# Kernel optimization log

Measured on AMD Instinct MI355X. Metric: run time of the kernel, lower is better.

Reference implementation:

```python
import math
import numpy as np
import jax
import jax.numpy as jnp
from jax import lax

D_MODEL = 1024
BATCH = 2
SEQ = 8192
DEPTH = 2

CTX_LEN = 256
GRID_W = 64
N_EVEN = (DEPTH + 1) // 2
N_ODD = DEPTH // 2

SSD_HEADS = 16
SSD_HEAD_DIM = 64
SSD_WIDTH = SSD_HEADS * SSD_HEAD_DIM
SSD_GROUPS = 2
SSD_STATE = 128
SSD_CHUNK = 128
CONV_K = 5
CONV_CH = SSD_WIDTH + 2 * SSD_GROUPS * SSD_STATE

GLA_HEADS = 4
GLA_KEY_DIM = 128
GLA_VAL_DIM = 256
GLA_K = GLA_HEADS * GLA_KEY_DIM
GLA_V = GLA_HEADS * GLA_VAL_DIM
GLA_RANK = 16
GLA_GATE_NORMALIZER = 16.0
GLA_CHUNK = 64

E_SPLITS = (SSD_WIDTH, CONV_CH, 2 * SSD_HEADS, GLA_K, GLA_K, GLA_V, GLA_V, 2 * GLA_RANK)
E_IN = SSD_WIDTH + CONV_CH + 2 * SSD_HEADS + 2 * GLA_K + 2 * GLA_V + 2 * GLA_RANK
E_MIX = SSD_WIDTH + GLA_V

ATT_HEADS = 16
ATT_KV_HEADS = 4
ATT_GROUP = ATT_HEADS // ATT_KV_HEADS
ATT_HEAD_DIM = 128
ATT_W = ATT_HEADS * ATT_HEAD_DIM
ATT_KV_W = ATT_KV_HEADS * ATT_HEAD_DIM
WINDOW = 128
ATT_BLOCK = 128
ROPE_BASE = 10000.0
ROPE_FREQS = ATT_HEAD_DIM // 4
O_IN = 2 * ATT_KV_W + 2 * ATT_W
NORM_EPS = 1e-6


def rms_norm(t, g):
    tf = t.astype(jnp.float32)
    y = tf * lax.rsqrt(jnp.mean(tf * tf, axis=-1, keepdims=True) + NORM_EPS)
    return (y * g.astype(jnp.float32)).astype(t.dtype)


def split_cols(t, sizes):
    idx = np.cumsum(np.array(sizes))[:-1].tolist()
    return jnp.split(t, idx, axis=-1)


def _flip(t):
    return jnp.flip(t, axis=1)


def adaln(cvec, w, b):
    mod = (jnp.dot(jax.nn.silu(cvec), w) + b)[:, None, :]
    return jnp.split(mod, 3, axis=-1)


def centered_dwconv(t, w, b):
    half = (w.shape[0] - 1) // 2
    out = lax.conv_general_dilated(t, w.astype(t.dtype)[:, None, :], window_strides=(1,), padding=[(half, half)],
                                   dimension_numbers=('NWC', 'WIO', 'NWC'), feature_group_count=t.shape[-1])
    return out + b.astype(t.dtype)


def ssd_scan(xs, dt, a, bm, cm, init):
    bsz, seq, _, hd = xs.shape
    T = SSD_CHUNK
    nc = seq // T
    G, R, N = SSD_GROUPS, SSD_HEADS // SSD_GROUPS, SSD_STATE
    xdt = (xs * dt[..., None]).reshape(bsz, nc, T, G, R, hd)
    cs = jnp.cumsum((dt * a).reshape(bsz, nc, T, G, R), axis=2)
    bm = bm.reshape(bsz, nc, T, G, N)
    cm = cm.reshape(bsz, nc, T, G, N)
    incl = jnp.tril(jnp.ones((T, T), bool))[:, :, None, None]
    seg = jnp.exp(jnp.where(incl, cs[:, :, :, None] - cs[:, :, None, :], -jnp.inf))
    cb = jnp.einsum('bcign,bcjgn->bcijg', cm, bm)
    y_diag = jnp.einsum('bcijg,bcijgr,bcjgrp->bcigrp', cb, seg, xdt)
    u = jnp.einsum('bctgn,bctgr,bctgrp->bcgrpn', bm, jnp.exp(cs[:, :, -1:] - cs), xdt)
    chunk_decay = jnp.exp(cs[:, :, -1])

    def step(state, inp):
        d, uc = inp
        return d[..., None, None] * state + uc, state

    final, starts = lax.scan(step, init, (jnp.moveaxis(chunk_decay, 1, 0), jnp.moveaxis(u, 1, 0)))
    starts = jnp.moveaxis(starts, 0, 1)
    y_off = jnp.einsum('bcign,bcigr,bcgrpn->bcigrp', cm, jnp.exp(cs), starts)
    return (y_diag + y_off).reshape(bsz, seq, SSD_HEADS, hd), final


def ssd_mixer(z, xbc, dt_raw, conv_w, conv_b, dt_bias, a_log, d_skip, norm_g, init):
    bsz, seq, _ = z.shape
    xbc = jax.nn.silu(centered_dwconv(xbc, conv_w, conv_b))
    xs, bm, cm = split_cols(xbc, (SSD_WIDTH, SSD_GROUPS * SSD_STATE, SSD_GROUPS * SSD_STATE))
    xs = xs.reshape(bsz, seq, SSD_HEADS, SSD_HEAD_DIM)
    bm = bm.reshape(bsz, seq, SSD_GROUPS, SSD_STATE)
    cm = cm.reshape(bsz, seq, SSD_GROUPS, SSD_STATE)
    dt = jax.nn.softplus(dt_raw.reshape(bsz, seq, 2, SSD_HEADS) + dt_bias.astype(jnp.float32))
    a = -jnp.exp(a_log.astype(jnp.float32))
    y_f, fin_f = ssd_scan(xs, dt[:, :, 0], a[0], bm, cm, init[0])
    y_b, fin_b = ssd_scan(_flip(xs), _flip(dt[:, :, 1]), a[1], _flip(bm), _flip(cm), init[1])
    y = y_f + _flip(y_b) + d_skip.astype(jnp.float32)[:, None] * xs
    gsz = SSD_WIDTH // SSD_GROUPS
    y = y.reshape(bsz, seq, SSD_GROUPS, gsz) * jax.nn.silu(z).reshape(bsz, seq, SSD_GROUPS, gsz)
    y = rms_norm(y, norm_g.reshape(SSD_GROUPS, gsz))
    return y.reshape(bsz, seq, SSD_WIDTH), (fin_f, fin_b)


def gla_scan(q, k, v, lg, init):
    bsz, seq, nh, dk = q.shape
    dv = v.shape[-1]
    T = GLA_CHUNK
    nc = seq // T
    q = q.reshape(bsz, nc, T, nh, dk) * (dk ** -0.5)
    k = k.reshape(bsz, nc, T, nh, dk)
    v = v.reshape(bsz, nc, T, nh, dv)
    cs = jnp.cumsum(lg.reshape(bsz, nc, T, nh, dk), axis=2)
    q_dec = q * jnp.exp(cs)
    att = jnp.einsum('bcihd,bcjhd->bchij', q_dec, k * jnp.exp(-cs))
    att = jnp.where(jnp.tril(jnp.ones((T, T), bool)), att, 0.0)
    o_intra = jnp.einsum('bchij,bcjhe->bcihe', att, v)
    u = jnp.einsum('bcthd,bcthe->bchde', k * jnp.exp(cs[:, :, -1:] - cs), v)
    chunk_decay = jnp.exp(cs[:, :, -1])

    def step(state, inp):
        d, uc = inp
        return d[..., None] * state + uc, state

    final, starts = lax.scan(step, init, (jnp.moveaxis(chunk_decay, 1, 0), jnp.moveaxis(u, 1, 0)))
    starts = jnp.moveaxis(starts, 0, 1)
    o_inter = jnp.einsum('bcthd,bchde->bcthe', q_dec, starts)
    return (o_intra + o_inter).reshape(bsz, seq, nh, dv), final


def gla_mixer(q, k, v, g, g_lr, gate_w, gate_b, norm_g, init):
    bsz, seq, _ = q.shape
    lr = g_lr.reshape(bsz, seq, 2, GLA_RANK)
    logits = jnp.einsum('bldr,drk->bldk', lr, gate_w.astype(jnp.float32)) + gate_b.astype(jnp.float32)
    lg = (jax.nn.log_sigmoid(logits) / GLA_GATE_NORMALIZER).reshape(bsz, seq, 2, GLA_HEADS, GLA_KEY_DIM)
    qh = q.reshape(bsz, seq, GLA_HEADS, GLA_KEY_DIM)
    kh = k.reshape(bsz, seq, GLA_HEADS, GLA_KEY_DIM)
    vh = v.reshape(bsz, seq, GLA_HEADS, GLA_VAL_DIM)
    o_f, fin_f = gla_scan(qh, kh, vh, lg[:, :, 0], init[0])
    o_b, fin_b = gla_scan(_flip(qh), _flip(kh), _flip(vh), _flip(lg[:, :, 1]), init[1])
    o = rms_norm(o_f + _flip(o_b), norm_g.reshape(GLA_HEADS, GLA_VAL_DIM)).reshape(bsz, seq, GLA_V)
    return o * jax.nn.silu(g), (fin_f, fin_b)


def even_layer(x, xc, c, c_ctx, norm_g, mod_w, mod_b, w_in, conv_w, conv_b, dt_bias, a_log, d_skip,
               ssd_norm, gla_gate_w, gla_gate_b, gla_norm, w_out, update_ctx):
    f32 = jnp.float32

    def branch_inputs(stream, cvec):
        shift, scale, gate = adaln(cvec, mod_w, mod_b)
        h = rms_norm(stream, norm_g) * (1 + scale) + shift
        return [p.astype(f32) for p in split_cols(jnp.dot(h, w_in), E_SPLITS)], gate

    def mixers(parts, ssd_init, gla_init):
        z, xbc, dt_raw, q, k, v, g, g_lr = parts
        y_ssd, ssd_fin = ssd_mixer(z, xbc, dt_raw, conv_w, conv_b, dt_bias, a_log, d_skip, ssd_norm, ssd_init)
        y_gla, gla_fin = gla_mixer(q, k, v, g, g_lr, gla_gate_w, gla_gate_b, gla_norm, gla_init)
        return jnp.concatenate([y_ssd, y_gla], axis=-1), ssd_fin, gla_fin

    bsz = x.shape[0]
    ssd0 = jnp.zeros((bsz, SSD_GROUPS, SSD_HEADS // SSD_GROUPS, SSD_HEAD_DIM, SSD_STATE), f32)
    gla0 = jnp.zeros((bsz, GLA_HEADS, GLA_KEY_DIM, GLA_VAL_DIM), f32)
    ctx_parts, ctx_gate = branch_inputs(xc, c_ctx[None])
    y_c, ssd_fin, gla_fin = mixers(ctx_parts, (ssd0, ssd0), (gla0, gla0))
    lat_parts, lat_gate = branch_inputs(x, c)
    y, _, _ = mixers(lat_parts, ssd_fin, gla_fin)
    x = x + (lat_gate * jnp.dot(y, w_out)).astype(x.dtype)
    if update_ctx:
        xc = xc + (ctx_gate * jnp.dot(y_c, w_out)).astype(xc.dtype)
    return x, xc


def axial_rope_tables(seq):
    rows = seq // GRID_W
    row = jnp.repeat(jnp.arange(rows, dtype=jnp.float32), GRID_W)
    col = jnp.tile(jnp.arange(GRID_W, dtype=jnp.float32), rows)
    inv = 1.0 / (ROPE_BASE ** (jnp.arange(ROPE_FREQS, dtype=jnp.float32) / ROPE_FREQS))
    ang = jnp.stack([row[:, None] * inv, col[:, None] * inv], axis=1)
    return jnp.cos(ang), jnp.sin(ang)


def apply_axial_rope(t, cos, sin):
    bsz, seq, nh, dh = t.shape
    t = t.reshape(bsz, seq, nh, 2, 2, ROPE_FREQS)
    t1, t2 = t[..., 0, :], t[..., 1, :]
    cs = cos[None, :, None]
    sn = sin[None, :, None]
    return jnp.stack([t1 * cs - t2 * sn, t2 * cs + t1 * sn], axis=-2).reshape(bsz, seq, nh, dh)


def _heads(t, n):
    return t.reshape(t.shape[0], t.shape[1], n, ATT_HEAD_DIM)


def band_blocks(t, nb):
    tp = jnp.pad(t, ((0, 0), (ATT_BLOCK, ATT_BLOCK), (0, 0), (0, 0)))
    tp = tp.reshape(t.shape[0], nb + 2, ATT_BLOCK, t.shape[2], t.shape[3])
    return jnp.concatenate([tp[:, :-2], tp[:, 1:-1], tp[:, 2:]], axis=2)


def band_mask(nb, seq):
    qpos = jnp.arange(nb)[:, None] * ATT_BLOCK + jnp.arange(ATT_BLOCK)[None]
    kpos = (jnp.arange(nb)[:, None] - 1) * ATT_BLOCK + jnp.arange(3 * ATT_BLOCK)[None]
    inside = (kpos >= 0) & (kpos < seq)
    return (jnp.abs(qpos[:, :, None] - kpos[:, None, :]) <= WINDOW) & inside[:, None, :]


def attend_with_sink(qb, key_sets, sink):
    scores = []
    for k, _, mask in key_sets:
        spec = 'bnqhgd,bnkhd->bnhgqk' if k.ndim == 5 else 'bnqhgd,bkhd->bnhgqk'
        s = jnp.einsum(spec, qb, k)
        if mask is not None:
            s = jnp.where(mask[None, :, None, None], s, -jnp.inf)
        scores.append(s)
    sink_l = sink.reshape(ATT_KV_HEADS, ATT_GROUP)[None, None, :, :, None, None]
    m = sink_l
    for s in scores:
        m = jnp.maximum(m, jnp.max(s, axis=-1, keepdims=True))
    denom = jnp.exp(sink_l - m)[..., 0]
    out = 0.0
    for s, (_, v, _) in zip(scores, key_sets):
        p = jnp.exp(s - m)
        denom = denom + jnp.sum(p, axis=-1)
        spec = 'bnhgqk,bnkhd->bnqhgd' if v.ndim == 5 else 'bnhgqk,bkhd->bnqhgd'
        out = out + jnp.einsum(spec, p, v)
    return out / jnp.moveaxis(denom, -1, 2)[..., None]


def odd_layer(x, xc, c, c_ctx, norm_g, mod_w, mod_b, w_in, q_norm, k_norm, sink, w_out, update_ctx):
    f32 = jnp.float32
    bsz, seq, _ = x.shape
    n_ctx = xc.shape[1]
    scale = ATT_HEAD_DIM ** -0.5
# ... rest of the reference not shown
```

## Files before the change

kernel.hip:

```cpp
#include <hip/hip_runtime.h>
#include <hip/hip_cooperative_groups.h>
#include <stdint.h>
#include <math.h>
#include <cstdio>
namespace cg = cooperative_groups;
#ifndef PROBE_MASK
#define PROBE_MASK 0u
#endif

typedef unsigned short bf16_t;
#define DEV __device__ __forceinline__

DEV float bf2f(bf16_t v) { return __uint_as_float(((unsigned)v) << 16); }
typedef float f32x2_t __attribute__((ext_vector_type(2))); typedef __bf16 bf16x2_t __attribute__((ext_vector_type(2)));
DEV unsigned pk2(float lo, float hi) { const f32x2_t v = {lo, hi}; const bf16x2_t b = __builtin_convertvector(v, bf16x2_t); return __builtin_bit_cast(unsigned, b); }
DEV bf16_t f2bf(float f) { return (bf16_t)(pk2(f, 0.f) & 0xffffu); }
DEV float fexp(float x) { return __builtin_amdgcn_exp2f(x * 1.4426950408889634f); }
DEV float siluf(float x) { return x / (1.f + fexp(-x)); }
DEV float silu_fast(float x) { return x * __builtin_amdgcn_rcpf(1.f + fexp(-x)); }
DEV float softplusf(float x) { return x > 20.f ? x : log1pf(fexp(x)); }
DEV float logsigmoidf(float x) { return fminf(x, 0.f) - log1pf(fexp(-fabsf(x))); }

constexpr int D = 1024, NB = 2, SEQ = 8192, CTXL = 256;
constexpr int ML = NB * SEQ;
// ... 245 lines not shown
#undef PG8_BAR
#undef PG8_SCHED
}
}
#define LAS __attribute__((address_space(3)))
typedef unsigned v4u __attribute__((ext_vector_type(4)));
typedef float f32x4 __attribute__((ext_vector_type(4)));
typedef short bf16x8 __attribute__((ext_vector_type(8)));
#define LDS_WAIT() asm volatile("s_waitcnt lgkmcnt(0)" ::: "memory")
constexpr int NWAVES = 8;
constexpr int LDS_BYTES = 147456;
constexpr int MISC_OFF = 147456 - 128;

struct Params { const float* in[26]; float* out; unsigned char* ws; int ph_lo, ph_hi, rep, pad; };

DEV float wave_sum(float v) {
#pragma unroll
  for (int o = 1; o < 64; o <<= 1) v += __shfl_xor(v, o);
  return v;
}

DEV int w1_dest_row(int n) {
  if (n < 1024) return n;
  if (n < 2560) return 2048 + (n - 1024);
  if (n < 2592) return 5632 + (n - 2560);
  if (n < 3104) return 3584 + (n - 2592);
  if (n < 3616) return 4096 + (n - 3104);
  if (n < 4640) return 4608 + (n - 3616);
  if (n < 5664) return 1024 + (n - 4640);
  return n;
// ... 130 lines not shown
  }
}
typedef short s16x4 __attribute__((ext_vector_type(4)));
DEV s16x4 tr_read(const LAS bf16_t* p) { return __builtin_bit_cast(s16x4, __builtin_amdgcn_ds_read_tr16_b64_v4i16((LAS s16x4*)p)); }
DEV void attn_phase(bf16_t* Q1, const bf16_t* K1, const bf16_t* V1, const bf16_t* G1, const float* sink, const float* qn, const float* kn, LAS unsigned char* lds, bool wr) {
  constexpr int KP = 136, VP = 144;
  LAS bf16_t* Ks = (LAS bf16_t*)lds;
  LAS bf16_t* Vs = (LAS bf16_t*)(lds + 2 * 64 * KP * 2);
  LAS float* dsc = (LAS float*)(lds + 2 * 64 * KP * 2 + 2 * 64 * VP * 2);
  const int tid = threadIdx.x, lane = tid & 63, wid = tid >> 6, r = lane & 15, Qd = lane >> 4;
  float mb;
  { float a = fmaxf(fabsf(qn[lane]), fabsf(qn[64 + lane])), b = fmaxf(fabsf(kn[lane]), fabsf(kn[64 + lane]));
#pragma unroll
    for (int o = 1; o < 64; o <<= 1) { a = fmaxf(a, __shfl_xor(a, o)); b = fmaxf(b, __shfl_xor(b, o)); }
    mb = a * b * 11.313708498984761f * 1.4426950408889634f; }
  for (int task = blockIdx.x; task < 1024; task += gridDim.x) {
    const int b = task >> 9, kvh = (task >> 7) & 3, qt = task & 127;
    const int hq = kvh * 4 + (wid >> 1), qoff = (wid & 1) * 32;
    const size_t qrow0 = (size_t)b * SEQ + qt * 64 + qoff;
    bf16x8 qf[2][4];
#pragma unroll
    for (int m = 0; m < 2; ++m)
#pragma unroll
      for (int ks = 0; ks < 4; ++ks) qf[m][ks] = *(const bf16x8*)(Q1 + (qrow0 + 16 * m + r) * 2048 + hq * 128 + ks * 32 + 8 * Qd);
    const int tlo = (2 - qt) > 0 ? (2 - qt) : 0, thi = (129 - qt) < 4 ? (129 - qt) : 4, nband = thi - tlo + 1, ntile = nband + 4;
    const int skey = tid >> 4, sch = tid & 15;
    v4u kreg[2], vreg[2];
#define TILE_ROW0(i) ((i) < nband ? (size_t)b * SEQ + (size_t)(qt - 2 + tlo + (i)) * 64 : (size_t)ML + b * CTXL + ((i) - nband) * 64)
#define LOAD_TILE(i) do { const size_t r0_ = TILE_ROW0(i); _Pragma("unroll") for (int h_ = 0; h_ < 2; ++h_) { const size_t go_ = (r0_ + skey + 32 * h_) * 512 + kvh * 128 + sch * 8; kreg[h_] = *(const v4u*)(K1 + go_); vreg[h_] = *(const v4u*)(V1 + go_); } } while (0)
#define STORE_TILE(buf) do { _Pragma("unroll") for (int h_ = 0; h_ < 2; ++h_) { *(LAS v4u*)(Ks + (buf) * 64 * KP + (skey + 32 * h_) * KP + sch * 8) = kreg[h_]; *(LAS v4u*)(Vs + (buf) * 64 * VP + (skey + 32 * h_) * VP + sch * 8) = vreg[h_]; } } while (0)
    LOAD_TILE(0);
// ... 116 lines not shown
#pragma unroll
      for (int u = 0; u < 16; ++u) { run += dtv[u] * a; v[u] = run; }
      float off = 0.f;
#pragma unroll
      for (int sgi = 0; sgi < 7; ++sgi) { const float tot = __shfl(run, cl + 8 * sgi); off += (sgi < seg) ? tot : 0.f; }
#pragma unroll
      for (int u = 0; u < 16; ++u) { const int s = seg * 16 + u, t = dir ? 127 - s : s; const size_t row = (size_t)gc * 128 + t; SDT[row * 32 + col] = dtv[u]; SCS[row * 32 + col] = v[u] + off; }
      if (seg == 7) SDEC[(gc * 16 + h) * 2 + dir] = fexp(run + off);
    }
  }
}
DEV void ssd_u_phase(const bf16_t* XC, const float* SDT, const float* SCS, bf16_t* ST, LAS unsigned char* lds) {
  constexpr int XP = 272, BP = 144;
  LAS bf16_t* Xs = (LAS bf16_t*)lds; LAS bf16_t* Bs = (LAS bf16_t*)(lds + 128 * XP * 2); LAS float* wtab = (LAS float*)(lds + 128 * XP * 2 + 128 * BP * 2);
  const int tid = threadIdx.x, lane = tid & 63, wid = tid >> 6, r = lane & 15, Qd = lane >> 4, hl = wid >> 1, dir = wid & 1;
  for (int task = blockIdx.x; task < NCH * 4; task += gridDim.x) {
    const int gc = task >> 2, g = (task >> 1) & 1, hh = task & 1; const size_t r0 = (size_t)gc * 128; const int h0 = g * 8 + hh * 4;
    __syncthreads();
#pragma unroll
    for (int i = 0; i < 8; ++i) { const int cid = tid + 512 * i, row = cid >> 5, ch = cid & 31; *(LAS v4u*)(Xs + row * XP + ch * 8) = *(const v4u*)(XC + (r0 + row) * 1536 + h0 * 64 + ch * 8); }
#pragma unroll
    for (int i = 0; i < 4; ++i) { const int cid = tid + 512 * i, row = cid >> 4, ch = cid & 15; *(LAS v4u*)(Bs + row * BP + ch * 8) = *(const v4u*)(XC + (r0 + row) * 1536 + 1024 + g * 128 + ch * 8); }
#pragma unroll
    for (int i = 0; i < 2; ++i) { const int e = tid + 512 * i, combo = e >> 7, t = e & 127, col = (combo & 1) * 16 + h0 + (combo >> 1);
      const float cs_end = SCS[(r0 + ((combo & 1) ? 0 : 127)) * 32 + col]; wtab[e] = fexp(cs_end - SCS[(r0 + t) * 32 + col]) * SDT[(r0 + t) * 32 + col]; }
    __syncthreads();
    const LAS float* wt = wtab + wid * 128;
    bf16_t* Sp = ST + ((((size_t)gc * 16 + h0 + hl) * 2 + dir) * 64) * 128;
#pragma unroll 1
    for (int pp = 0; pp < 2; ++pp) {
      f32x4 acc[8][2];
#pragma unroll
      for (int nt = 0; nt < 8; ++nt) { acc[nt][0] = (f32x4){0.f, 0.f, 0.f, 0.f}; acc[nt][1] = (f32x4){0.f, 0.f, 0.f, 0.f}; }
#pragma unroll 1
      for (int k = 0; k < 4; ++k) {
        const f32x4 wlo = *(const LAS f32x4*)(wt + 32 * k + 4 * Qd), whi = *(const LAS f32x4*)(wt + 32 * k + 16 + 4 * Qd);
        bf16x8 xf[2];
#pragma unroll
        for (int pt = 0; pt < 2; ++pt) {
          const s16x4 lo = tr_read(Xs + (32 * k + 4 * Qd + (r >> 2)) * XP + hl * 64 + 32 * pp + 16 * pt + 4 * (r & 3));
// ... 39 lines not shown
}
DEV bf16x8 scale_frag(bf16x8 f, float s) {
  bf16x8 o;
#pragma unroll
  for (int e = 0; e < 8; e += 2) { const unsigned w = pk2(bf2f((bf16_t)f[e]) * s, bf2f((bf16_t)f[e + 1]) * s); o[e] = (short)(w & 0xffff); o[e + 1] = (short)(w >> 16); }
  return o;
}
DEV void ssd_y_phase(const bf16_t* XC, const float* SDT, const float* SCS, const bf16_t* ST, const float* d_skip, bf16_t* Y0, float* SSQ, LAS unsigned char* lds, bool wr) {
  constexpr int XP = 272, BP = 136, SP = 72;
  LAS bf16_t* Xs = (LAS bf16_t*)lds; LAS bf16_t* Bs = (LAS bf16_t*)(lds + 128 * XP * 2);
  LAS float* tab = (LAS float*)(lds + 128 * XP * 2 + 128 * BP * 2);
  LAS float* ssq = tab + 4 * 4 * 128;
  LAS bf16_t* stg = (LAS bf16_t*)(ssq + 4 * 128);
  const int tid = threadIdx.x, lane = tid & 63, wid = tid >> 6, r = lane & 15, Qd = lane >> 4, hl = wid >> 1, ih = wid & 1;
  LAS bf16_t* mystg = stg + wid * 16 * SP;
  for (int task = blockIdx.x; task < NCH * 4; task += gridDim.x) {
    const int gc = task >> 2, g = (task >> 1) & 1, hh = task & 1; const size_t r0 = (size_t)gc * 128; const int h0 = g * 8 + hh * 4, h = h0 + hl;
    bf16x8 cstrip[4], cf[4][4];
#pragma unroll
    for (int ks = 0; ks < 4; ++ks) cstrip[ks] = *(const bf16x8*)(XC + (r0 + 16 * wid + r) * 1536 + 1280 + g * 128 + 32 * ks + 8 * Qd);
#pragma unroll
    for (int m = 0; m < 4; ++m)
#pragma unroll
      for (int ks = 0; ks < 4; ++ks) cf[m][ks] = *(const bf16x8*)(XC + (r0 + 64 * ih + 16 * m + r) * 1536 + 1280 + g * 128 + 32 * ks + 8 * Qd);
    __syncthreads();
#pragma unroll
    for (int i = 0; i < 8; ++i) { const int cid = tid + 512 * i, row = cid >> 5, ch = cid & 31; *(LAS v4u*)(Xs + row * XP + ch * 8) = *(const v4u*)(XC + (r0 + row) * 1536 + h0 * 64 + ch * 8); }
#pragma unroll
    for (int i = 0; i < 4; ++i) { const int cid = tid + 512 * i, row = cid >> 4, ch = cid & 15; *(LAS v4u*)(Bs + row * BP + ch * 8) = *(const v4u*)(XC + (r0 + row) * 1536 + 1024 + g * 128 + ch * 8); }
#pragma unroll
    for (int i = 0; i < 4; ++i) { const int e = tid + 512 * i, hq = e >> 9, which = (e >> 7) & 3, t = e & 127; const int col = (which & 1) * 16 + h0 + hq;
      tab[e] = (which < 2 ? SCS : SDT)[(r0 + t) * 32 + col]; }
    __syncthreads();
    {
      f32x4 cb[8];
#pragma unroll
      for (int t = 0; t < 8; ++t) { f32x4 c = {0.f, 0.f, 0.f, 0.f};
#pragma unroll
        for (int ks = 0; ks < 4; ++ks) { const bf16x8 bfr = *(const LAS bf16x8*)(Bs + (16 * t + r) * BP + 32 * ks + 8 * Qd); c = __builtin_amdgcn_mfma_f32_16x16x32_bf16(bfr, cstrip[ks], c, 0, 0, 0); }
        cb[t] = c; }
      __syncthreads();
#pragma unroll
      for (int t = 0; t < 8; ++t) *(LAS unsigned long long*)(Bs + (16 * wid + r) * BP + 16 * t + 4 * Qd) = (unsigned long long)pk2(cb[t][0], cb[t][1]) | ((unsigned long long)pk2(cb[t][2], cb[t][3]) << 32);
      __syncthreads();
    }
    const LAS float* csf = tab + hl * 512; const LAS float* csb = csf + 128; const LAS float* dtf = csf + 256; const LAS float* dtb = csf + 384;
    const float dsk = d_skip[h];
    f32x4 y[4][4];
#pragma unroll
    for (int m = 0; m < 4; ++m)
#pragma unroll
      for (int pt = 0; pt < 4; ++pt) y[m][pt] = (f32x4){0.f, 0.f, 0.f, 0.f};
#pragma unroll 1
    for (int dir = 0; dir < 2; ++dir) {
      const LAS float* csd = dir ? csb : csf; float sc[4];
#pragma unroll
      for (int m = 0; m < 4; ++m)
#pragma unroll
        for (int ks = 0; ks < 4; ++ks) asm volatile("" : "+v"(cf[m][ks]));
#pragma unroll
      for (int m = 0; m < 4; ++m) sc[m] = fexp(csd[64 * ih + 16 * m + r]);
      const bf16_t* Sp = ST + (((size_t)gc * 16 + h) * 2 + dir) * 8192 + lane * 8;
#pragma unroll
      for (int ks = 0; ks < 4; ++ks) {
        bf16x8 sf[4];
#pragma unroll
        for (int pt = 0; pt < 4; ++pt) sf[pt] = *(const bf16x8*)(Sp + (pt * 4 + ks) * 512);
#pragma unroll
        for (int m = 0; m < 4; ++m) { const bf16x8 a = scale_frag(cf[m][ks], sc[m]);
#pragma unroll
          for (int pt = 0; pt < 4; ++pt) y[m][pt] = __builtin_amdgcn_mfma_f32_16x16x32_bf16(a, sf[pt], y[m][pt], 0, 0, 0);
          __builtin_amdgcn_sched_barrier(0); }
      }
    }
#pragma unroll 1
    for (int m = 0; m < 4; ++m) {
      const int i0 = 64 * ih + 16 * m, i = i0 + r;
      const float cfi = csf[i], cbi = csb[i];
#pragma unroll 1
      for (int k2 = 0; k2 < 4; ++k2) {
        const int j0 = 32 * k2 + 8 * Qd;
        const v4u cbv = *(const LAS v4u*)(Bs + i * BP + j0);
        const float cbe[8] = {__uint_as_float(cbv.x << 16), __uint_as_float(cbv.x & 0xffff0000u), __uint_as_float(cbv.y << 16), __uint_as_float(cbv.y & 0xffff0000u), __uint_as_float(cbv.z << 16), __uint_as_float(cbv.z & 0xffff0000u), __uint_as_float(cbv.w << 16), __uint_as_float(cbv.w & 0xffff0000u)};
        float pv[8];
        const bool dofwd = (32 * k2 <= i0 + 15), dobwd = (32 * k2 + 31 >= i0);
#pragma unroll
        for (int e = 0; e < 8; ++e) pv[e] = (j0 + e == i) ? dsk : 0.f;
        if (dofwd) { const f32x4 a0 = *(const LAS f32x4*)(csf + j0), a1 = *(const LAS f32x4*)(csf + j0 + 4), d0 = *(const LAS f32x4*)(dtf + j0), d1 = *(const LAS f32x4*)(dtf + j0 + 4);
          const float jc[8] = {a0.x, a0.y, a0.z, a0.w, a1.x, a1.y, a1.z, a1.w}; const float jd[8] = {d0.x, d0.y, d0.z, d0.w, d1.x, d1.y, d1.z, d1.w};
#pragma unroll
          for (int e = 0; e < 8; ++e) pv[e] += cbe[e] * fexp(j0 + e <= i ? cfi - jc[e] : -INFINITY) * jd[e]; }
        if (dobwd) { const f32x4 a0 = *(const LAS f32x4*)(csb + j0), a1 = *(const LAS f32x4*)(csb + j0 + 4), d0 = *(const LAS f32x4*)(dtb + j0), d1 = *(const LAS f32x4*)(dtb + j0 + 4);
          const float jc[8] = {a0.x, a0.y, a0.z, a0.w, a1.x, a1.y, a1.z, a1.w}; const float jd[8] = {d0.x, d0.y, d0.z, d0.w, d1.x, d1.y, d1.z, d1.w};
#pragma unroll
          for (int e = 0; e < 8; ++e) pv[e] += cbe[e] * fexp(j0 + e >= i ? cbi - jc[e] : -INFINITY) * jd[e]; }
        const unsigned w0 = pk2(pv[0], pv[1]), w1 = pk2(pv[2], pv[3]), w2 = pk2(pv[4], pv[5]), w3 = pk2(pv[6], pv[7]);
        const bf16x8 pa = (bf16x8){(short)(w0 & 0xffff), (short)(w0 >> 16), (short)(w1 & 0xffff), (short)(w1 >> 16), (short)(w2 & 0xffff), (short)(w2 >> 16), (short)(w3 & 0xffff), (short)(w3 >> 16)};
#pragma unroll
        for (int pt = 0; pt < 4; ++pt) {
          const s16x4 lo = tr_read(Xs + (32 * k2 + 8 * Qd + (r >> 2)) * XP + hl * 64 + 16 * pt + 4 * (r & 3));
          const s16x4 hi = tr_read(Xs + (32 * k2 + 8 * Qd + 4 + (r >> 2)) * XP + hl * 64 + 16 * pt + 4 * (r & 3));
          const bf16x8 xf = (bf16x8){lo[0], lo[1], lo[2], lo[3], hi[0], hi[1], hi[2], hi[3]};
          y[0][pt] = __builtin_amdgcn_mfma_f32_16x16x32_bf16(pa, xf, y[0][pt], 0, 0, 0);
        }
      }
#pragma unroll
      for (int pt = 0; pt < 4; ++pt)
#pragma unroll
        for (int jj = 0; jj < 4; ++jj) mystg[(4 * Qd + jj) * SP + 16 * pt + r] = f2bf(y[0][pt][jj]);
      LDS_WAIT(); asm volatile("" ::: "memory");
#pragma unroll
      for (int q = 0; q < 2; ++q) { const int c = lane + 64 * q, rowl = c >> 3, ch = c & 7; const int il = 64 * ih + 16 * m + rowl;
        const v4u yv = *(const LAS v4u*)(mystg + rowl * SP + ch * 8); bf16_t* zp = Y0 + (r0 + il) * 2048 + h * 64 + ch * 8; const v4u zv = *(const v4u*)zp;
        const float v0 = __uint_as_float(yv.x << 16) * __uint_as_float(zv.x << 16), v1 = __uint_as_float(yv.x & 0xffff0000u) * __uint_as_float(zv.x & 0xffff0000u);
        const float v2 = __uint_as_float(yv.y << 16) * __uint_as_float(zv.y << 16), v3 = __uint_as_float(yv.y & 0xffff0000u) * __uint_as_float(zv.y & 0xffff0000u);
        const float v4 = __uint_as_float(yv.z << 16) * __uint_as_float(zv.z << 16), v5 = __uint_as_float(yv.z & 0xffff0000u) * __uint_as_float(zv.z & 0xffff0000u);
        const float v6 = __uint_as_float(yv.w << 16) * __uint_as_float(zv.w << 16), v7 = __uint_as_float(yv.w & 0xffff0000u) * __uint_as_float(zv.w & 0xffff0000u);
        float ss = (v0 * v0 + v1 * v1) + (v2 * v2 + v3 * v3) + (v4 * v4 + v5 * v5) + (v6 * v6 + v7 * v7);
        ss += __shfl_xor(ss, 1); ss += __shfl_xor(ss, 2); ss += __shfl_xor(ss, 4);
        v4u ov; ov.x = pk2(v0, v1); ov.y = pk2(v2, v3); ov.z = pk2(v4, v5); ov.w = pk2(v6, v7);
        if (wr) *(v4u*)zp = ov;
        if (ch == 0) ssq[hl * 128 + il] = ss; }
      LDS_WAIT(); asm volatile("" ::: "memory");
#pragma unroll
      for (int pt = 0; pt < 4; ++pt) { y[0][pt] = y[1][pt]; y[1][pt] = y[2][pt]; y[2][pt] = y[3][pt]; }
    }
    __syncthreads();
    if (tid < 128) SSQ[((r0 + tid) * 2 + g) * 2 + hh] = (ssq[tid] + ssq[128 + tid]) + (ssq[256 + tid] + ssq[384 + tid]);
  }
}

constexpr size_t WS_GCSC = 237 * MiB + 4 * MiB;
typedef _Float16 h16_t;
typedef _Float16 h16x8 __attribute__((ext_vector_type(8)));
DEV const h16_t* gcs_row(const h16_t* lat, const h16_t* ctx, size_t row) { return row < (size_t)ML ? lat + row * 1024 : ctx + (row - ML) * 1024; }
DEV h16_t* gcs_row_w(h16_t* lat, h16_t* ctx, size_t row) { return row < (size_t)ML ? lat + row * 1024 : ctx + (row - ML) * 1024; }
DEV float logsig_fast(float x) { return fminf(x, 0.f) - 0.6931471805599453f * __builtin_amdgcn_logf(1.f + __builtin_amdgcn_exp2f(-1.4426950408889634f * fabsf(x))); }
DEV void gla_cs_phase(const float* DTLR, const float* gw, const float* gb, h16_t* GCSL, h16_t* GCSC, float* GDEC, LAS unsigned char* lds) {
// ... 23 lines not shown
#pragma unroll
      for (int u = 0; u < 8; ++u) { run += lg[u]; tile[u * 64 + lane] = (h16_t)run; }
      LDS_WAIT(); asm volatile("" ::: "memory");
      { const int u = lane >> 3, ch = lane & 7, s = s0 + u, t = dir ? 127 - s : s;
        *(v4u*)(gcs_row_w(GCSL, GCSC, (size_t)gc * 128 + t) + dir * 512 + (k - lane) + ch * 8) = *(const LAS v4u*)(tile + u * 64 + ch * 8); }
      LDS_WAIT(); asm volatile("" ::: "memory");
    }
    GDEC[((gc * 4 + (k >> 7)) * 2 + dir) * 128 + (k & 127)] = fexp(run);
    LDS_WAIT(); asm volatile("" ::: "memory");
  }
}
DEV void gla_u_phase(const bf16_t* K0, const bf16_t* V0, const h16_t* GCSL, const h16_t* GCSC, bf16_t* ST, LAS unsigned char* lds) {
  constexpr int VP = 272, KP = 144;
  LAS bf16_t* Vs = (LAS bf16_t*)lds; LAS bf16_t* Kd = (LAS bf16_t*)(lds + 128 * VP * 2);
  const int tid = threadIdx.x, lane = tid & 63, wid = tid >> 6, r = lane & 15, Qd = lane >> 4;
  for (int task = blockIdx.x; task < NCH * 4; task += gridDim.x) {
    const int gc = task >> 2, h = task & 3; const size_t r0 = (size_t)gc * 128;
    __syncthreads();
#pragma unroll
    for (int i = 0; i < 8; ++i) { const int cid = tid + 512 * i, row = cid >> 5, ch = cid & 31; *(LAS v4u*)(Vs + row * VP + ch * 8) = *(const v4u*)(V0 + (r0 + row) * 1024 + h * 256 + ch * 8); }
#pragma unroll
    for (int i = 0; i < 4; ++i) { const int cid = tid + 512 * i, t = cid >> 4, ch = cid & 15;
      const v4u kv = *(const v4u*)(K0 + (r0 + t) * 512 + h * 128 + ch * 8);
      const float kf[8] = {__uint_as_float(kv.x << 16), __uint_as_float(kv.x & 0xffff0000u), __uint_as_float(kv.y << 16), __uint_as_float(kv.y & 0xffff0000u), __uint_as_float(kv.z << 16), __uint_as_float(kv.z & 0xffff0000u), __uint_as_float(kv.w << 16), __uint_as_float(kv.w & 0xffff0000u)};
#pragma unroll
      for (int dir = 0; dir < 2; ++dir) {
        const h16x8 ce = *(const h16x8*)(gcs_row(GCSL, GCSC, r0 + (dir ? 0 : 127)) + dir * 512 + h * 128 + ch * 8), ct = *(const h16x8*)(gcs_row(GCSL, GCSC, r0 + t) + dir * 512 + h * 128 + ch * 8);
        v4u o; o.x = pk2(kf[0] * fexp((float)ce[0] - (float)ct[0]), kf[1] * fexp((float)ce[1] - (float)ct[1])); o.y = pk2(kf[2] * fexp((float)ce[2] - (float)ct[2]), kf[3] * fexp((float)ce[3] - (float)ct[3]));
        o.z = pk2(kf[4] * fexp((float)ce[4] - (float)ct[4]), kf[5] * fexp((float)ce[5] - (float)ct[5])); o.w = pk2(kf[6] * fexp((float)ce[6] - (float)ct[6]), kf[7] * fexp((float)ce[7] - (float)ct[7]));
        *(LAS v4u*)(Kd + dir * 128 * KP + t * KP + ch * 8) = o; } }
    __syncthreads();
// ... 39 lines not shown
      for (int q = 0; q < 6; ++q) { const int gc = SCAN_GC(s0 + q); u[q] = *(const unsigned long long*)(ST + (((size_t)gc * 4 + h) * 2 + dir) * 32768 + e4 * 4); dec[q] = *(const f32x4*)(GDEC + ((gc * 4 + h) * 2 + dir) * 128 + d0); }
#pragma unroll
      for (int q = 0; q < 6; ++q) { const int gc = SCAN_GC(s0 + q);
        if (wr) *(unsigned long long*)(ST + (((size_t)gc * 4 + h) * 2 + dir) * 32768 + e4 * 4) = (unsigned long long)pk2(S0, S1) | ((unsigned long long)pk2(S2, S3) << 32);
        const unsigned lo = (unsigned)u[q], hi = (unsigned)(u[q] >> 32);
        S0 = dec[q].x * S0 + __uint_as_float(lo << 16); S1 = dec[q].y * S1 + __uint_as_float(lo & 0xffff0000u); S2 = dec[q].z * S2 + __uint_as_float(hi << 16); S3 = dec[q].w * S3 + __uint_as_float(hi & 0xffff0000u); }
    }
#undef SCAN_GC
  }
}
DEV void gla_o_phase(const bf16_t* Q0, const bf16_t* K0, const bf16_t* V0, const h16_t* GCSL, const h16_t* GCSC, const bf16_t* ST, const float* gla_norm, const float* SSQ, const float* ssd_norm, bf16_t* Y0, LAS unsigned char* lds, bool wr) {
  constexpr int VP = 272, KP = 136;
  LAS bf16_t* Vs = (LAS bf16_t*)lds; LAS bf16_t* Kd = (LAS bf16_t*)(lds + 128 * VP * 2);
  const int tid = threadIdx.x, lane = tid & 63, wid = tid >> 6, r = lane & 15, Qd = lane >> 4;
  const float scale = 0.08838834764831845f;
  for (int task = blockIdx.x; task < NCH * 4; task += gridDim.x) {
    const int gc = task >> 2, h = task & 3; const size_t r0 = (size_t)gc * 128;
    __syncthreads();
#pragma unroll
    for (int i = 0; i < 8; ++i) { const int cid = tid + 512 * i, row = cid >> 5, ch = cid & 31; *(LAS v4u*)(Vs + row * VP + ch * 8) = *(const v4u*)(V0 + (r0 + row) * 1024 + h * 256 + ch * 8); }
#pragma unroll
    for (int i = 0; i < 4; ++i) { const int cid = tid + 512 * i, t = cid >> 4, ch = cid & 15;
      const v4u kv = *(const v4u*)(K0 + (r0 + t) * 512 + h * 128 + ch * 8);
      const float kf[8] = {__uint_as_float(kv.x << 16), __uint_as_float(kv.x & 0xffff0000u), __uint_as_float(kv.y << 16), __uint_as_float(kv.y & 0xffff0000u), __uint_as_float(kv.z << 16), __uint_as_float(kv.z & 0xffff0000u), __uint_as_float(kv.w << 16), __uint_as_float(kv.w & 0xffff0000u)};
#pragma unroll
      for (int dir = 0; dir < 2; ++dir) {
        const h16x8 ct = *(const h16x8*)(gcs_row(GCSL, GCSC, r0 + t) + dir * 512 + h * 128 + ch * 8);
        v4u o; o.x = pk2(kf[0] * fexp(-(float)ct[0]), kf[1] * fexp(-(float)ct[1])); o.y = pk2(kf[2] * fexp(-(float)ct[2]), kf[3] * fexp(-(float)ct[3]));
        o.z = pk2(kf[4] * fexp(-(float)ct[4]), kf[5] * fexp(-(float)ct[5])); o.w = pk2(kf[6] * fexp(-(float)ct[6]), kf[7] * fexp(-(float)ct[7]));
        *(LAS v4u*)(Kd + dir * 128 * KP + t * KP + ch * 8) = o; } }
    __syncthreads();
// ... 134 lines not shown
            __builtin_amdgcn_fence(__ATOMIC_ACQUIRE, "agent");
            xb_add(&bar[XB_XGEN(b.x)], 1u);
            asm volatile("s_waitcnt vmcnt(0)" ::: "memory");
        } else {
            XB_SPIN(xb_ld(&bar[XB_XGEN(b.x)]) == gen, bar);
            __builtin_amdgcn_fence(__ATOMIC_ACQUIRE, "agent");
            asm volatile("s_waitcnt vmcnt(0)" ::: "memory");
        }
    }
    __syncthreads();
}

__global__ void __launch_bounds__(NWAVES * 64, 2) mega(Params p) {
  extern __shared__ __attribute__((aligned(16))) unsigned char lds_raw[];
  LAS unsigned char* lds = (LAS unsigned char*)lds_raw;
  cg::grid_group grid = cg::this_grid();
  volatile LAS unsigned* MISC = (volatile LAS unsigned*)(lds + MISC_OFF);
  if (threadIdx.x < 16) MISC[threadIdx.x] = 0u;
  __syncthreads();
  XcdBarrier bar = xcd_barrier_post((unsigned*)(p.ws + WS_CTL), MISC + 8);
  unsigned char* ws = p.ws;
  float* MOD = (float*)(ws + WS_MOD);
  bf16_t* H0 = (bf16_t*)p.out; float* X1 = p.out;
  const int lo = p.ph_lo, hi = p.ph_hi;
  if (lo < 0) grid.sync();
#define IN(k) (lo <= (k) && (k) < hi)
#define SEAM(k) do { if ((k) + 1 < hi) xcd_barrier(bar); } while (0)
#define PH(k, ...) if (IN(k)) { if ((PROBE_MASK >> (k)) & 1u) { const bool wr = (p.rep < 0); (void)wr; __VA_ARGS__; xcd_barrier(bar); } { const bool wr = true; (void)wr; __VA_ARGS__; } SEAM(k); }
  PH(0, prologue_phase(p, lds))
  PH(1, prep_phase(p.in[0], p.in[2], p.in[4], MOD, H0))
  PH(2, {
    pg8::Gemm g{H0, (const bf16_t*)(ws + WS_W1T), MA, E_INP, D}; pg8::StaticOrder S; S.init(MA, E_INP, gridDim.x, (int)blockIdx.x);
    pg8::EpiProj0 E{(bf16_t*)(ws + WS_Y0), (bf16_t*)(ws + WS_XBC), (bf16_t*)(ws + WS_Q0), (bf16_t*)(ws + WS_K0), (bf16_t*)(ws + WS_V0), (float*)(ws + WS_DTLR)};
    pg8::gemm_phase<pg8::EpiProj0, pg8::StaticOrder, true, true>(lds, g, S, E); })
  PH(3, ssd_prep_phase((const bf16_t*)(ws + WS_XBC), p.in[8], p.in[9], (bf16_t*)p.out, (const float*)(ws + WS_DTLR), p.in[10], p.in[11], (float*)((char*)p.out + DO_SDT), (float*)((char*)p.out + DO_SCS), (float*)(ws + WS_SDEC)))
  PH(4, { ssd_u_phase((const bf16_t*)p.out, (const float*)((char*)p.out + DO_SDT), (const float*)((char*)p.out + DO_SCS), (bf16_t*)(ws + WS_STATE), lds);
    { const int nbusy = (NCH * 4) % (int)gridDim.x, nfree = (int)gridDim.x - nbusy;
      if ((int)blockIdx.x >= nbusy || nfree <= 0) { __syncthreads(); late_weights(p, lds, nfree > 0 ? (int)blockIdx.x - nbusy : (int)blockIdx.x, nfree > 0 ? nfree : (int)gridDim.x); } } })
  PH(5, ssd_scan_phase((bf16_t*)(ws + WS_STATE), (const float*)(ws + WS_SDEC), wr))
  PH(6, ssd_y_phase((const bf16_t*)p.out, (const float*)((char*)p.out + DO_SDT), (const float*)((char*)p.out + DO_SCS), (const bf16_t*)(ws + WS_STATE), p.in[12], (bf16_t*)(ws + WS_Y0), (float*)(ws + WS_SSQ), lds, wr))
  PH(7, gla_cs_phase((const float*)(ws + WS_DTLR), p.in[14], p.in[15], (h16_t*)p.out, (h16_t*)(ws + WS_GCSC), (float*)(ws + WS_GDEC), lds))
  PH(8, gla_u_phase((const bf16_t*)(ws + WS_K0), (const bf16_t*)(ws + WS_V0), (const h16_t*)p.out, (const h16_t*)(ws + WS_GCSC), (bf16_t*)(ws + WS_STATE), lds))
  PH(9, gla_scan_phase((bf16_t*)(ws + WS_STATE), (const float*)(ws + WS_GDEC), wr))
  PH(10, gla_o_phase((const bf16_t*)(ws + WS_Q0), (const bf16_t*)(ws + WS_K0), (const bf16_t*)(ws + WS_V0), (const h16_t*)p.out, (const h16_t*)(ws + WS_GCSC), (const bf16_t*)(ws + WS_STATE), p.in[16], (const float*)(ws + WS_SSQ), p.in[13], (bf16_t*)(ws + WS_Y0), lds, wr))
  PH(11, {
    pg8::Gemm g{(const bf16_t*)(ws + WS_Y0), (const bf16_t*)(ws + WS_W2T), ML, D, 2048}; pg8::StaticOrder S; S.init(ML, D, gridDim.x, (int)blockIdx.x);
    pg8::EpiResid E{p.in[0], X1, MOD, true};
    pg8::gemm_phase<pg8::EpiResid, pg8::StaticOrder, true, true>(lds, g, S, E);
    const float* ctx = p.in[2]; float* XC1 = (float*)(ws + WS_XC1); const float* gate = MOD + 2 * 3072 + 2048;
    small_gemm((const bf16_t*)(ws + WS_Y0) + (size_t)ML * 2048, 2048, (const bf16_t*)(ws + WS_W2T), 2048, 2048, MC, D,
               [=](int m, int n, float v) { XC1[(size_t)m * D + n] = ctx[(size_t)m * D + n] + gate[n] * v; }); })
  PH(12, prep_phase(X1, (const float*)(ws + WS_XC1), p.in[18], MOD + 3 * 3072, (bf16_t*)(ws + WS_H1)))
  PH(13, {
// ... 40 lines not shown
```

Baseline: 1.232 ms.

## Remap tasks across XCDs via virtual block index and vectorize SSD table loads

Adds a virtual block index that permutes blockIdx so that consecutive task IDs land on the same XCD, where hardware dispatches blocks round-robin across 8 XCDs. The attention, SSD and GLA chunk phases and the late-weights split all use it, so neighbouring chunks share an L2. The SSD u and y phases now build their LDS tables with f32x4 vector loads from fewer threads, and ssd_y prefetches the Y0 gate values into registers before the MFMA loop. The unused grid.sync and cooperative grid object are removed, and PROBE_SKIP debug switches are added that do nothing by default.

```diff
diff --git a/kernel.hip b/kernel.hip
--- a/kernel.hip
+++ b/kernel.hip
@@ -4,6 +4,9 @@
 #include <math.h>
 #include <cstdio>
 namespace cg = cooperative_groups;
+#ifndef PROBE_SKIP
+#define PROBE_SKIP 0
+#endif
 #ifndef PROBE_MASK
 #define PROBE_MASK 0u
 #endif
@@ -283,6 +286,7 @@
 
 struct Params { const float* in[26]; float* out; unsigned char* ws; int ph_lo, ph_hi, rep, pad; };
 
+DEV int virt_block() { const int G = (int)gridDim.x, b = (int)blockIdx.x; return (G % 8 == 0) ? (b % 8) * (G / 8) + b / 8 : b; }
 DEV float wave_sum(float v) {
 #pragma unroll
   for (int o = 1; o < 64; o <<= 1) v += __shfl_xor(v, o);
@@ -443,7 +447,7 @@
 #pragma unroll
     for (int o = 1; o < 64; o <<= 1) { a = fmaxf(a, __shfl_xor(a, o)); b = fmaxf(b, __shfl_xor(b, o)); }
     mb = a * b * 11.313708498984761f * 1.4426950408889634f; }
-  for (int task = blockIdx.x; task < 1024; task += gridDim.x) {
+  for (int task = virt_block(); task < 1024; task += gridDim.x) {
     const int b = task >> 9, kvh = (task >> 7) & 3, qt = task & 127;
     const int hq = kvh * 4 + (wid >> 1), qoff = (wid & 1) * 32;
     const size_t qrow0 = (size_t)b * SEQ + qt * 64 + qoff;
@@ -590,16 +594,16 @@
   constexpr int XP = 272, BP = 144;
   LAS bf16_t* Xs = (LAS bf16_t*)lds; LAS bf16_t* Bs = (LAS bf16_t*)(lds + 128 * XP * 2); LAS float* wtab = (LAS float*)(lds + 128 * XP * 2 + 128 * BP * 2);
   const int tid = threadIdx.x, lane = tid & 63, wid = tid >> 6, r = lane & 15, Qd = lane >> 4, hl = wid >> 1, dir = wid & 1;
-  for (int task = blockIdx.x; task < NCH * 4; task += gridDim.x) {
+  for (int task = virt_block(); task < NCH * 4; task += gridDim.x) {
     const int gc = task >> 2, g = (task >> 1) & 1, hh = task & 1; const size_t r0 = (size_t)gc * 128; const int h0 = g * 8 + hh * 4;
     __syncthreads();
 #pragma unroll
     for (int i = 0; i < 8; ++i) { const int cid = tid + 512 * i, row = cid >> 5, ch = cid & 31; *(LAS v4u*)(Xs + row * XP + ch * 8) = *(const v4u*)(XC + (r0 + row) * 1536 + h0 * 64 + ch * 8); }
 #pragma unroll
     for (int i = 0; i < 4; ++i) { const int cid = tid + 512 * i, row = cid >> 4, ch = cid & 15; *(LAS v4u*)(Bs + row * BP + ch * 8) = *(const v4u*)(XC + (r0 + row) * 1536 + 1024 + g * 128 + ch * 8); }
-#pragma unroll
-    for (int i = 0; i < 2; ++i) { const int e = tid + 512 * i, combo = e >> 7, t = e & 127, col = (combo & 1) * 16 + h0 + (combo >> 1);
-      const float cs_end = SCS[(r0 + ((combo & 1) ? 0 : 127)) * 32 + col]; wtab[e] = fexp(cs_end - SCS[(r0 + t) * 32 + col]) * SDT[(r0 + t) * 32 + col]; }
+    if (tid < 256) { const int d_ = tid >> 7, t = tid & 127;
+      const f32x4 ce = *(const f32x4*)(SCS + (r0 + (d_ ? 0 : 127)) * 32 + d_ * 16 + h0), ct = *(const f32x4*)(SCS + (r0 + t) * 32 + d_ * 16 + h0), dt = *(const f32x4*)(SDT + (r0 + t) * 32 + d_ * 16 + h0);
+      wtab[(0 * 2 + d_) * 128 + t] = fexp(ce.x - ct.x) * dt.x; wtab[(1 * 2 + d_) * 128 + t] = fexp(ce.y - ct.y) * dt.y; wtab[(2 * 2 + d_) * 128 + t] = fexp(ce.z - ct.z) * dt.z; wtab[(3 * 2 + d_) * 128 + t] = fexp(ce.w - ct.w) * dt.w; }
     __syncthreads();
     const LAS float* wt = wtab + wid * 128;
     bf16_t* Sp = ST + ((((size_t)gc * 16 + h0 + hl) * 2 + dir) * 64) * 128;
@@ -669,7 +673,7 @@
   LAS bf16_t* stg = (LAS bf16_t*)(ssq + 4 * 128);
   const int tid = threadIdx.x, lane = tid & 63, wid = tid >> 6, r = lane & 15, Qd = lane >> 4, hl = wid >> 1, ih = wid & 1;
   LAS bf16_t* mystg = stg + wid * 16 * SP;
-  for (int task = blockIdx.x; task < NCH * 4; task += gridDim.x) {
+  for (int task = virt_block(); task < NCH * 4; task += gridDim.x) {
     const int gc = task >> 2, g = (task >> 1) & 1, hh = task & 1; const size_t r0 = (size_t)gc * 128; const int h0 = g * 8 + hh * 4, h = h0 + hl;
     bf16x8 cstrip[4], cf[4][4];
 #pragma unroll
@@ -683,9 +687,8 @@
     for (int i = 0; i < 8; ++i) { const int cid = tid + 512 * i, row = cid >> 5, ch = cid & 31; *(LAS v4u*)(Xs + row * XP + ch * 8) = *(const v4u*)(XC + (r0 + row) * 1536 + h0 * 64 + ch * 8); }
 #pragma unroll
     for (int i = 0; i < 4; ++i) { const int cid = tid + 512 * i, row = cid >> 4, ch = cid & 15; *(LAS v4u*)(Bs + row * BP + ch * 8) = *(const v4u*)(XC + (r0 + row) * 1536 + 1024 + g * 128 + ch * 8); }
-#pragma unroll
-    for (int i = 0; i < 4; ++i) { const int e = tid + 512 * i, hq = e >> 9, which = (e >> 7) & 3, t = e & 127; const int col = (which & 1) * 16 + h0 + hq;
-      tab[e] = (which < 2 ? SCS : SDT)[(r0 + t) * 32 + col]; }
+    { const int which = tid >> 7, t = tid & 127; const f32x4 v = *(const f32x4*)((which < 2 ? SCS : SDT) + (r0 + t) * 32 + (which & 1) * 16 + h0);
+      tab[0 * 512 + which * 128 + t] = v.x; tab[1 * 512 + which * 128 + t] = v.y; tab[2 * 512 + which * 128 + t] = v.z; tab[3 * 512 + which * 128 + t] = v.w; }
     __syncthreads();
     {
       f32x4 cb[8];
@@ -706,6 +709,7 @@
     for (int m = 0; m < 4; ++m)
 #pragma unroll
       for (int pt = 0; pt < 4; ++pt) y[m][pt] = (f32x4){0.f, 0.f, 0.f, 0.f};
+    if (wr || !(PROBE_SKIP & 1))
 #pragma unroll 1
     for (int dir = 0; dir < 2; ++dir) {
       const LAS float* csd = dir ? csb : csf; float sc[4];
@@ -732,6 +736,10 @@
     for (int m = 0; m < 4; ++m) {
       const int i0 = 64 * ih + 16 * m, i = i0 + r;
       const float cfi = csf[i], cbi = csb[i];
+      v4u zpre[2];
+#pragma unroll
+      for (int q = 0; q < 2; ++q) { const int c = lane + 64 * q; zpre[q] = *(const v4u*)(Y0 + (r0 + i0 + (c >> 3)) * 2048 + h * 64 + (c & 7) * 8); }
+      if (wr || !(PROBE_SKIP & 2))
 #pragma unroll 1
       for (int k2 = 0; k2 < 4; ++k2) {
         const int j0 = 32 * k2 + 8 * Qd;
@@ -759,6 +767,7 @@
           y[0][pt] = __builtin_amdgcn_mfma_f32_16x16x32_bf16(pa, xf, y[0][pt], 0, 0, 0);
         }
       }
+      if (wr || !(PROBE_SKIP & 4)) {
 #pragma unroll
       for (int pt = 0; pt < 4; ++pt)
 #pragma unroll
@@ -766,7 +775,7 @@
       LDS_WAIT(); asm volatile("" ::: "memory");
 #pragma unroll
       for (int q = 0; q < 2; ++q) { const int c = lane + 64 * q, rowl = c >> 3, ch = c & 7; const int il = 64 * ih + 16 * m + rowl;
-        const v4u yv = *(const LAS v4u*)(mystg + rowl * SP + ch * 8); bf16_t* zp = Y0 + (r0 + il) * 2048 + h * 64 + ch * 8; const v4u zv = *(const v4u*)zp;
+        const v4u yv = *(const LAS v4u*)(mystg + rowl * SP + ch * 8); bf16_t* zp = Y0 + (r0 + il) * 2048 + h * 64 + ch * 8; const v4u zv = zpre[q];
         const float v0 = __uint_as_float(yv.x << 16) * __uint_as_float(zv.x << 16), v1 = __uint_as_float(yv.x & 0xffff0000u) * __uint_as_float(zv.x & 0xffff0000u);
         const float v2 = __uint_as_float(yv.y << 16) * __uint_as_float(zv.y << 16), v3 = __uint_as_float(yv.y & 0xffff0000u) * __uint_as_float(zv.y & 0xffff0000u);
         const float v4 = __uint_as_float(yv.z << 16) * __uint_as_float(zv.z << 16), v5 = __uint_as_float(yv.z & 0xffff0000u) * __uint_as_float(zv.z & 0xffff0000u);
@@ -777,6 +786,7 @@
         if (wr) *(v4u*)zp = ov;
         if (ch == 0) ssq[hl * 128 + il] = ss; }
       LDS_WAIT(); asm volatile("" ::: "memory");
+      }
 #pragma unroll
       for (int pt = 0; pt < 4; ++pt) { y[0][pt] = y[1][pt]; y[1][pt] = y[2][pt]; y[2][pt] = y[3][pt]; }
     }
@@ -830,7 +840,7 @@
   constexpr int VP = 272, KP = 144;
   LAS bf16_t* Vs = (LAS bf16_t*)lds; LAS bf16_t* Kd = (LAS bf16_t*)(lds + 128 * VP * 2);
   const int tid = threadIdx.x, lane = tid & 63, wid = tid >> 6, r = lane & 15, Qd = lane >> 4;
-  for (int task = blockIdx.x; task < NCH * 4; task += gridDim.x) {
+  for (int task = virt_block(); task < NCH * 4; task += gridDim.x) {
     const int gc = task >> 2, h = task & 3; const size_t r0 = (size_t)gc * 128;
     __syncthreads();
 #pragma unroll
@@ -900,7 +910,7 @@
   LAS bf16_t* Vs = (LAS bf16_t*)lds; LAS bf16_t* Kd = (LAS bf16_t*)(lds + 128 * VP * 2);
   const int tid = threadIdx.x, lane = tid & 63, wid = tid >> 6, r = lane & 15, Qd = lane >> 4;
   const float scale = 0.08838834764831845f;
-  for (int task = blockIdx.x; task < NCH * 4; task += gridDim.x) {
+  for (int task = virt_block(); task < NCH * 4; task += gridDim.x) {
     const int gc = task >> 2, h = task & 3; const size_t r0 = (size_t)gc * 128;
     __syncthreads();
 #pragma unroll
@@ -1065,7 +1075,6 @@
 __global__ void __launch_bounds__(NWAVES * 64, 2) mega(Params p) {
   extern __shared__ __attribute__((aligned(16))) unsigned char lds_raw[];
   LAS unsigned char* lds = (LAS unsigned char*)lds_raw;
-  cg::grid_group grid = cg::this_grid();
   volatile LAS unsigned* MISC = (volatile LAS unsigned*)(lds + MISC_OFF);
   if (threadIdx.x < 16) MISC[threadIdx.x] = 0u;
   __syncthreads();
@@ -1074,7 +1083,6 @@
   float* MOD = (float*)(ws + WS_MOD);
   bf16_t* H0 = (bf16_t*)p.out; float* X1 = p.out;
   const int lo = p.ph_lo, hi = p.ph_hi;
-  if (lo < 0) grid.sync();
 #define IN(k) (lo <= (k) && (k) < hi)
 #define SEAM(k) do { if ((k) + 1 < hi) xcd_barrier(bar); } while (0)
 #define PH(k, ...) if (IN(k)) { if ((PROBE_MASK >> (k)) & 1u) { const bool wr = (p.rep < 0); (void)wr; __VA_ARGS__; xcd_barrier(bar); } { const bool wr = true; (void)wr; __VA_ARGS__; } SEAM(k); }
@@ -1087,7 +1095,7 @@
   PH(3, ssd_prep_phase((const bf16_t*)(ws + WS_XBC), p.in[8], p.in[9], (bf16_t*)p.out, (const float*)(ws + WS_DTLR), p.in[10], p.in[11], (float*)((char*)p.out + DO_SDT), (float*)((char*)p.out + DO_SCS), (float*)(ws + WS_SDEC)))
   PH(4, { ssd_u_phase((const bf16_t*)p.out, (const float*)((char*)p.out + DO_SDT), (const float*)((char*)p.out + DO_SCS), (bf16_t*)(ws + WS_STATE), lds);
     { const int nbusy = (NCH * 4) % (int)gridDim.x, nfree = (int)gridDim.x - nbusy;
-      if ((int)blockIdx.x >= nbusy || nfree <= 0) { __syncthreads(); late_weights(p, lds, nfree > 0 ? (int)blockIdx.x - nbusy : (int)blockIdx.x, nfree > 0 ? nfree : (int)gridDim.x); } } })
+      const int vb_ = virt_block(); if (vb_ >= nbusy || nfree <= 0) { __syncthreads(); late_weights(p, lds, nfree > 0 ? vb_ - nbusy : vb_, nfree > 0 ? nfree : (int)gridDim.x); } } })
   PH(5, ssd_scan_phase((bf16_t*)(ws + WS_STATE), (const float*)(ws + WS_SDEC), wr))
   PH(6, ssd_y_phase((const bf16_t*)p.out, (const float*)((char*)p.out + DO_SDT), (const float*)((char*)p.out + DO_SCS), (const bf16_t*)(ws + WS_STATE), p.in[12], (bf16_t*)(ws + WS_Y0), (float*)(ws + WS_SSQ), lds, wr))
   PH(7, gla_cs_phase((const float*)(ws + WS_DTLR), p.in[14], p.in[15], (h16_t*)p.out, (h16_t*)(ws + WS_GCSC), (float*)(ws + WS_GDEC), lds))
```

New measurement: 1.202 ms. 2.4% less time.
